# Kernel tuning notes

Hardware: AMD Instinct MI355X
Metric: run time of the kernel (lower is better)

## Reference

```python
import jax, jax.numpy as jnp
from jax import lax
import numpy as np


D_MODEL = 1024
BATCH = 32
SEQ = 2048
DEPTH = 2

HEAD_DIM = D_MODEL // 16
MIX_WIDTH = D_MODEL // 2
FOX_HEADS = MIX_WIDTH // HEAD_DIM
SWA_Q_HEADS = MIX_WIDTH // HEAD_DIM
SWA_KV_HEADS = 2
SWA_WINDOW = 128
MLSTM_HEADS = 4
MLSTM_HEAD_DIM = MIX_WIDTH // MLSTM_HEADS
CONV_WIDTH = 4
D_FF = 4 * D_MODEL
N_BRANCHES = 3
BLOCK = 128
ROPE_THETA = 10000.0
EPS = 1e-6

IN_SPLITS = (
    MIX_WIDTH, MIX_WIDTH, MIX_WIDTH, FOX_HEADS,
    SWA_Q_HEADS * HEAD_DIM, SWA_KV_HEADS * HEAD_DIM, SWA_KV_HEADS * HEAD_DIM,
    MIX_WIDTH, MIX_WIDTH, MIX_WIDTH, MLSTM_HEADS, MLSTM_HEADS, MIX_WIDTH,
    N_BRANCHES * D_MODEL,
)
IN_WIDTH = sum(IN_SPLITS)


def _rmsnorm(x, g):
    xf = x.astype(jnp.float32)
    y = xf * lax.rsqrt(jnp.mean(xf * xf, axis=-1, keepdims=True) + EPS)
    return (y * g.astype(jnp.float32)).astype(x.dtype)


def _rope_tables(seq, dim):
    inv = ROPE_THETA ** (-jnp.arange(0, dim, 2, dtype=jnp.float32) / dim)
    ang = jnp.arange(seq, dtype=jnp.float32)[:, None] * inv[None, :]
    return jnp.cos(ang), jnp.sin(ang)


def _rope(x, cos, sin):
    xf = x.astype(jnp.float32)
    x1, x2 = jnp.split(xf, 2, axis=-1)
    c = cos[None, :, None, :]
    s = sin[None, :, None, :]
    return jnp.concatenate([x1 * c - x2 * s, x1 * s + x2 * c], axis=-1).astype(x.dtype)


def _fox_attention(q, k, v, f_logit):
    B, S, H, Dh = q.shape
    nb = S // BLOCK
    scale = Dh ** -0.5
    c = jnp.cumsum(jax.nn.log_sigmoid(f_logit.astype(jnp.float32)), axis=1).transpose(0, 2, 1)
    qb = q.reshape(B, nb, BLOCK, H, Dh).transpose(1, 0, 2, 3, 4)
    cb = c.reshape(B, H, nb, BLOCK).transpose(2, 0, 1, 3)
    k_pos = jnp.arange(S)

    def one_block(args):
        i, qi, ci = args
        logits = jnp.einsum('bqhd,bshd->bhqs', qi, k, preferred_element_type=jnp.float32) * scale
        logits = logits + ci[..., :, None] - c[:, :, None, :]
        q_pos = i * BLOCK + jnp.arange(BLOCK)
        mask = k_pos[None, :] <= q_pos[:, None]
        p = jax.nn.softmax(jnp.where(mask, logits, -jnp.inf), axis=-1)
        return jnp.einsum('bhqs,bshd->bqhd', p.astype(v.dtype), v)

    out = lax.map(one_block, (jnp.arange(nb), qb, cb))
    return out.transpose(1, 0, 2, 3, 4).reshape(B, S, H * Dh)


def _swa_sink_attention(q, k, v, sinks):
    B, S, Hq, Dh = q.shape
    Hkv = k.shape[2]
    G = Hq // Hkv
    nb = S // BLOCK
    scale = Dh ** -0.5
    qb = q.reshape(B, nb, BLOCK, Hkv, G, Dh)

    def frame(t):
        tb = t.reshape(B, nb, BLOCK, Hkv, Dh)
        prev = jnp.pad(tb, ((0, 0), (1, 0), (0, 0), (0, 0), (0, 0)))[:, :-1]
        return jnp.concatenate([prev, tb], axis=2)

    kf, vf = frame(k), frame(v)
    logits = jnp.einsum('bnqhgd,bnkhd->bnhgqk', qb, kf, preferred_element_type=jnp.float32) * scale
    q_pos = jnp.arange(nb)[:, None, None] * BLOCK + jnp.arange(BLOCK)[None, :, None]
    k_pos = jnp.arange(nb)[:, None, None] * BLOCK - BLOCK + jnp.arange(2 * BLOCK)[None, None, :]
    mask = (k_pos <= q_pos) & (k_pos > q_pos - SWA_WINDOW) & (k_pos >= 0)
    logits = jnp.where(mask[None, :, None, None], logits, -jnp.inf)
    sink = jnp.broadcast_to(sinks.astype(jnp.float32).reshape(1, 1, Hkv, G, 1, 1), logits.shape[:-1] + (1,))
    p = jax.nn.softmax(jnp.concatenate([logits, sink], axis=-1), axis=-1)[..., :-1]
    out = jnp.einsum('bnhgqk,bnkhd->bnqhgd', p.astype(v.dtype), vf)
    return out.reshape(B, S, Hq * Dh)


def _causal_conv_silu(x, w, b):
    S = x.shape[1]
    W = w.shape[0]
    xp = jnp.pad(x, ((0, 0), (W - 1, 0), (0, 0)))
    y = b
    for j in range(W):
        y = y + xp[:, j:j + S] * w[j]
    return jax.nn.silu(y)


def _mlstm_chunkwise(q, k, v, i_logit, f_logit):
    B, S, H, Dh = q.shape
    L = BLOCK
    nc = S // L
    f32 = jnp.float32

    def chunks(t):
        return t.astype(f32).reshape(B, nc, L, H, -1).transpose(1, 0, 3, 2, 4)

    qc = chunks(q)
    kc = chunks(k) * (Dh ** -0.5)
    vc = chunks(v)
    ic = i_logit.astype(f32).reshape(B, nc, L, H).transpose(1, 0, 3, 2)
    bc = jnp.cumsum(jax.nn.log_sigmoid(f_logit.astype(f32)).reshape(B, nc, L, H).transpose(1, 0, 3, 2), axis=-1)
    causal = jnp.tril(jnp.ones((L, L), dtype=bool))

    def step(carry, xs):
        C, n, m = carry
        qi, ki, vi, ii, bi = xs
        a = bi + m[..., None]
        D = jnp.where(causal, bi[..., :, None] - bi[..., None, :] + ii[..., None, :], -jnp.inf)
        mt = jnp.maximum(a, jnp.max(D, axis=-1))
        w_inter = jnp.exp(a - mt)
        s = jnp.exp(D - mt[..., None]) * jnp.einsum('bhtd,bhsd->bhts', qi, ki)
        num = w_inter[..., None] * jnp.einsum('bhtd,bhde->bhte', qi, C) + jnp.einsum('bhts,bhse->bhte', s, vi)
        den = w_inter * jnp.einsum('bhtd,bhd->bht', qi, n) + jnp.sum(s, axis=-1)
        h = num / jnp.maximum(jnp.abs(den), jnp.exp(-mt))[..., None]
        bL = bi[..., -1]
        g = bL[..., None] - bi + ii
        m_new = jnp.maximum(bL + m, jnp.max(g, axis=-1))
        decay = jnp.exp(bL + m - m_new)
        wk = jnp.exp(g - m_new[..., None])
        C_new = decay[..., None, None] * C + jnp.einsum('bhs,bhsd,bhse->bhde', wk, ki, vi)
        n_new = decay[..., None] * n + jnp.einsum('bhs,bhsd->bhd', wk, ki)
        return (C_new, n_new, m_new), h

    init = (jnp.zeros((B, H, Dh, Dh), f32), jnp.zeros((B, H, Dh), f32), jnp.zeros((B, H), f32))
    _, hs = lax.scan(step, init, (qc, kc, vc, ic, bc))
    return hs.transpose(1, 0, 3, 2, 4).reshape(B, S, H, Dh)


def _hybrid_layer(x, cos, sin, norm_mix, w_in, fox_f_bias, fox_q_norm, fox_k_norm,
                  swa_q_norm, swa_k_norm, swa_sinks, conv_w, conv_b, mlstm_i_bias,
                  mlstm_f_bias, mlstm_out_norm, w_branch, w_out, norm_mlp, w_up, w_down):
    B, S, _ = x.shape
    h = _rmsnorm(x, norm_mix)
    u = jnp.einsum('bsd,de->bse', h, w_in)
    offsets = np.cumsum(IN_SPLITS)[:-1].tolist()
    fq, fk, fv, ff, sq, sk, sv, mq, mk, mv, mi, mf, mo, gl = jnp.split(u, offsets, axis=-1)

    def heads(t, n_heads):
        return t.reshape(B, S, n_heads, -1)

    y_fox = _fox_attention(_rmsnorm(heads(fq, FOX_HEADS), fox_q_norm),
                           _rmsnorm(heads(fk, FOX_HEADS), fox_k_norm),
                           heads(fv, FOX_HEADS), ff + fox_f_bias)
    sq = _rope(_rmsnorm(heads(sq, SWA_Q_HEADS), swa_q_norm), cos, sin)
    sk = _rope(_rmsnorm(heads(sk, SWA_KV_HEADS), swa_k_norm), cos, sin)
    y_swa = _swa_sink_attention(sq, sk, heads(sv, SWA_KV_HEADS), swa_sinks)
    qk = _causal_conv_silu(jnp.concatenate([mq, mk], axis=-1), conv_w, conv_b)
    mq, mk = jnp.split(qk, 2, axis=-1)
    hm = _mlstm_chunkwise(heads(mq, MLSTM_HEADS), heads(mk, MLSTM_HEADS), heads(mv, MLSTM_HEADS),
                          mi + mlstm_i_bias, mf + mlstm_f_bias)
    hm = _rmsnorm(hm, mlstm_out_norm.reshape(MLSTM_HEADS, MLSTM_HEAD_DIM)).reshape(B, S, MIX_WIDTH)
    y_mlstm = (hm * jax.nn.sigmoid(mo.astype(jnp.float32))).astype(x.dtype)

    gates = jax.nn.sigmoid(gl.reshape(B, S, N_BRANCHES, D_MODEL))
    merged = (gates[:, :, 0] * jnp.einsum('bsc,cd->bsd', y_fox, w_branch[0])
              + gates[:, :, 1] * jnp.einsum('bsc,cd->bsd', y_swa, w_branch[1])
              + gates[:, :, 2] * jnp.einsum('bsc,cd->bsd', y_mlstm, w_branch[2]))
    x = x + jnp.einsum('bsd,de->bse', merged, w_out)

    h2 = _rmsnorm(x, norm_mlp)
    act = jnp.square(jax.nn.relu(jnp.einsum('bsd,df->bsf', h2, w_up)))
    return x + jnp.einsum('bsf,fd->bsd', act, w_down)


def setup_inputs(seed: int = 0) -> dict:
    key = jax.random.key(seed)
    ks = jax.random.split(key, 20)
    f32 = jnp.float32
    nrm = lambda k, shape, s: jax.random.normal(k, shape, f32) * s
    gain = lambda k, shape: 1.0 + 0.05 * jax.random.normal(k, shape, f32)
    return {
        'x': nrm(ks[0], (BATCH, SEQ, D_MODEL), 1.0),
        'norm_mix': gain(ks[1], (DEPTH, D_MODEL)),
        'w_in': nrm(ks[2], (DEPTH, D_MODEL, IN_WIDTH), D_MODEL ** -0.5),
        'fox_f_bias': 3.0 + 0.5 * jax.random.normal(ks[3], (DEPTH, FOX_HEADS), f32),
        'fox_q_norm': gain(ks[4], (DEPTH, HEAD_DIM)),
        'fox_k_norm': gain(ks[5], (DEPTH, HEAD_DIM)),
        'swa_q_norm': gain(ks[6], (DEPTH, HEAD_DIM)),
        'swa_k_norm': gain(ks[7], (DEPTH, HEAD_DIM)),
        'swa_sinks': nrm(ks[8], (DEPTH, SWA_Q_HEADS), 0.5),
        'conv_w': nrm(ks[9], (DEPTH, CONV_WIDTH, 2 * MIX_WIDTH), CONV_WIDTH ** -0.5),
        'conv_b': nrm(ks[10], (DEPTH, 2 * MIX_WIDTH), 0.02),
        'mlstm_i_bias': nrm(ks[11], (DEPTH, MLSTM_HEADS), 0.1),
        'mlstm_f_bias': 3.0 + 0.5 * jax.random.normal(ks[12], (DEPTH, MLSTM_HEADS), f32),
        'mlstm_out_norm': gain(ks[13], (DEPTH, MIX_WIDTH)),
        'w_branch': nrm(ks[14], (DEPTH, N_BRANCHES, MIX_WIDTH, D_MODEL), MIX_WIDTH ** -0.5),
        'w_out': nrm(ks[15], (DEPTH, D_MODEL, D_MODEL), D_MODEL ** -0.5),
        'norm_mlp': gain(ks[16], (DEPTH, D_MODEL)),
        'w_up': nrm(ks[17], (DEPTH, D_MODEL, D_FF), D_MODEL ** -0.5),
        'w_down': nrm(ks[18], (DEPTH, D_FF, D_MODEL), D_FF ** -0.5),
    }


def reference(x, norm_mix, w_in, fox_f_bias, fox_q_norm, fox_k_norm, swa_q_norm, swa_k_norm,
              swa_sinks, conv_w, conv_b, mlstm_i_bias, mlstm_f_bias, mlstm_out_norm, w_branch,
              w_out, norm_mlp, w_up, w_down):
    S = x.shape[1]
    cos, sin = _rope_tables(S, HEAD_DIM)
    for l in range(DEPTH):
        x = _hybrid_layer(x, cos, sin, norm_mix[l], w_in[l], fox_f_bias[l], fox_q_norm[l],
                          fox_k_norm[l], swa_q_norm[l], swa_k_norm[l], swa_sinks[l], conv_w[l],
                          conv_b[l], mlstm_i_bias[l], mlstm_f_bias[l], mlstm_out_norm[l],
                          w_branch[l], w_out[l], norm_mlp[l], w_up[l], w_down[l])
    return x
```

## Files before the change

kernel.hip:

```cpp
#include <hip/hip_runtime.h>
#include <hip/hip_cooperative_groups.h>
#include <cstdio>
#include <cstdint>
#include <cmath>
namespace cg = cooperative_groups;
namespace pg8 {
#define PG8_LAS __attribute__((address_space(3)))
typedef unsigned short bf16_t;
typedef short bf16x8 __attribute__((ext_vector_type(8)));
typedef float f32x4 __attribute__((ext_vector_type(4)));
typedef unsigned u32x4 __attribute__((ext_vector_type(4)));
constexpr int BM = 256, BK = 64, HALF = 128, HTB = HALF * BK * 2  , STAGE_BYTES = 8 * HTB, NXCD = 8, WGM = 8;

__host__ __device__ __forceinline__ int lds_byte(int r, int c) { const int st = (r >> 4) * 2 + (c >> 5), rr = r & 15, cc = c & 31, ob = rr * 64 + cc * 2; return st * 1024 + (ob ^ (((ob >> 9) & 1) << 5)); }
__host__ __device__ __forceinline__ void stage_rc(int b, int& R, int& C) { const int st = b / 1024, sb = b % 1024, swz = sb ^ (((sb >> 9) & 1) << 5); R = (st >> 1) * 16 + swz / 64; C = (st & 1) * 32 + (swz % 64) / 2; }
__host__ __device__ __forceinline__ int perm32(int rho) { const int n = rho >> 4, i = rho & 15; return 8 * (i >> 2) + 4 * n + (i & 3); }

struct Unit { int pm, pn; };
struct Gemm { const bf16_t* A; const bf16_t* Bt; int M, N, K; };

struct StaticOrder {
    int nM, nN, nwg, G, c;
    __host__ __device__ void init(int M, int N, int G_, int c_) { nM = M / BM; nN = N / BM; nwg = nM * nN; G = G_; c = c_; }
    __host__ __device__ bool next(int i, Unit& u) const {
        const long L = (long)i * G + c; if (L >= nwg) return false;
        int wgid = (int)L; { const int q = nwg / NXCD, r = nwg % NXCD, xcd = wgid % NXCD, off = wgid / NXCD; wgid = (xcd < r ? xcd * (q + 1) : r * (q + 1) + (xcd - r) * q) + off; }
        const int nig = WGM * nN, gid = wgid / nig, fm = gid * WGM, gsz = (nM - fm) < WGM ? (nM - fm) : WGM;
        u.pm = fm + ((wgid % nig) % gsz); u.pn = (wgid % nig) / gsz; return true;
    }
    __device__ __forceinline__ void a_ready(const Unit&) const {}
    __device__ __forceinline__ void done(const Unit&) const {}
};


typedef unsigned u32x2 __attribute__((ext_vector_type(2)));
typedef float f32x2_t __attribute__((ext_vector_type(2)));
typedef __bf16 bf16x2_t __attribute__((ext_vector_type(2)));
__device__ __forceinline__ unsigned pk2(float lo, float hi) { f32x2_t v = {lo, hi}; bf16x2_t b = __builtin_convertvector(v, bf16x2_t); return __builtin_bit_cast(unsigned, b); }
__device__ __forceinline__ float bflo(unsigned w) { return __uint_as_float(w << 16); }
__device__ __forceinline__ float bfhi(unsigned w) { return __uint_as_float(w & 0xffff0000u); }
__device__ __forceinline__ float sigm(float x) { return __builtin_amdgcn_rcpf(1.f + __expf(-x)); }
__device__ __forceinline__ float rowscale(const float* rs, int row) {
    const f32x4* p = (const f32x4*)(rs + (size_t)row * 16);
    const f32x4 a = p[0], b = p[1], c = p[2], d = p[3];
    const float s = ((a[0] + a[1]) + (a[2] + a[3])) + ((b[0] + b[1]) + (b[2] + b[3])) + ((c[0] + c[1]) + (c[2] + c[3])) + ((d[0] + d[1]) + (d[2] + d[3]));
    return rsqrtf(s * (1.f / 1024.f) + 1e-6f);
}
struct EpiA {
    static constexpr bool PERM = true, AFTER_DRAIN = false;
    int mode, sub; const float* rs; bf16_t* out; int ldo; float* sg; const bf16_t* gate; int ldg; float* tmp;
    __device__ __forceinline__ void operator()(const f32x4 (&acc)[2][2][4][2], const Unit& u, int wr, int wc, int fr, int fq) const {
        const int row0 = u.pm * BM + wr * 64 + fr, colb = u.pn * BM + wc * 32 + 8 * fq;
        float rsv8[2][4];
        if (mode != 1) {
            f32x4 part[2][4];
#pragma unroll
            for (int ai = 0; ai < 2; ++ai)
#pragma unroll
                for (int m = 0; m < 4; ++m) part[ai][m] = *(const f32x4*)(rs + (size_t)(row0 + ai * HALF + m * 16) * 16 + 4 * fq);
#pragma unroll
            for (int ai = 0; ai < 2; ++ai)
#pragma unroll
                for (int m = 0; m < 4; ++m) { float sp = (part[ai][m][0] + part[ai][m][1]) + (part[ai][m][2] + part[ai][m][3]); sp += __shfl_xor(sp, 16); sp += __shfl_xor(sp, 32); rsv8[ai][m] = rsqrtf(sp * (1.f / 1024.f) + 1e-6f); }
        } else {
#pragma unroll
            for (int ai = 0; ai < 2; ++ai)
#pragma unroll
                for (int m = 0; m < 4; ++m) rsv8[ai][m] = 1.f;
        }
#pragma unroll
        for (int ai = 0; ai < 2; ++ai)
#pragma unroll
            for (int m = 0; m < 4; ++m) {
                const int row = row0 + ai * HALF + m * 16;
                const float rsv = rsv8[ai][m];
#pragma unroll
                for (int bj = 0; bj < 2; ++bj) {
                    const int col = colb + bj * HALF;
                    f32x4 v0 = acc[ai][bj][m][0] * rsv, v1 = acc[ai][bj][m][1] * rsv;
                    if (mode == 0) {
                        if (u.pn == 29) {
                            if (bj == 0 && wc == 0 && fq < 2) { float* q = sg + (size_t)row * 16 + 8 * fq; *(f32x4*)q = v0; *(f32x4*)(q + 4) = v1; }
                        } else {
                            if (u.pn >= 17) {
#pragma unroll
                                for (int e = 0; e < 4; ++e) { v0[e] = sigm(v0[e]); v1[e] = sigm(v1[e]); }
                            }
                            u32x4 w; w.x = pk2(v0[0], v0[1]); w.y = pk2(v0[2], v0[3]); w.z = pk2(v1[0], v1[1]); w.w = pk2(v1[2], v1[3]);
                            *(u32x4*)(out + (size_t)row * ldo + col) = w;
                        }
                    } else if (mode == 1) {
                        const u32x4 g = *(const u32x4*)(gate + (size_t)row * ldg + col);
                        f32x4 p0 = {v0[0] * bflo(g.x), v0[1] * bfhi(g.x), v0[2] * bflo(g.y), v0[3] * bfhi(g.y)};
                        f32x4 p1 = {v1[0] * bflo(g.z), v1[1] * bfhi(g.z), v1[2] * bflo(g.w), v1[3] * bfhi(g.w)};
                        float* tp = tmp + (size_t)row * 1024 + col;
                        if (sub == 0) { *(f32x4*)tp = p0; *(f32x4*)(tp + 4) = p1; }
                        else if (sub == 1) { *(f32x4*)tp = *(const f32x4*)tp + p0; *(f32x4*)(tp + 4) = *(const f32x4*)(tp + 4) + p1; }
                        else { p0 = p0 + *(const f32x4*)tp; p1 = p1 + *(const f32x4*)(tp + 4);
                            u32x4 w; w.x = pk2(p0[0], p0[1]); w.y = pk2(p0[2], p0[3]); w.z = pk2(p1[0], p1[1]); w.w = pk2(p1[2], p1[3]);
                            *(u32x4*)(out + (size_t)row * ldo + col) = w; }
                    } else {
#pragma unroll
                        for (int e = 0; e < 4; ++e) { const float a = fmaxf(v0[e], 0.f), b = fmaxf(v1[e], 0.f); v0[e] = a * a; v1[e] = b * b; }
                        u32x4 w; w.x = pk2(v0[0], v0[1]); w.y = pk2(v0[2], v0[3]); w.z = pk2(v1[0], v1[1]); w.w = pk2(v1[2], v1[3]);
                        *(u32x4*)(out + (size_t)row * ldo + col) = w;
                    }
                }
            }
    }
};
struct EpiB {
    static constexpr bool PERM = false, AFTER_DRAIN = false;
    const float* resid; float* out; bf16_t* xb; float* rs;
    __device__ __forceinline__ void operator()(const f32x4 (&acc)[2][2][4][2], const Unit& u, int wr, int wc, int fr, int fq) const {
        const int row0 = u.pm * BM + wr * 64 + fr, colb = u.pn * BM + wc * 32 + 4 * fq;
#pragma unroll
        for (int ai = 0; ai < 2; ++ai)
#pragma unroll
            for (int m = 0; m < 4; ++m) {
                const int row = row0 + ai * HALF + m * 16; float ss = 0.f;
#pragma unroll
                for (int bj = 0; bj < 2; ++bj)
#pragma unroll
                    for (int n = 0; n < 2; ++n) {
                        const size_t off = (size_t)row * 1024 + colb + bj * HALF + n * 16;
                        const f32x4 x = *(const f32x4*)(resid + off) + acc[ai][bj][m][n];
                        *(f32x4*)(out + off) = x;
                        u32x2 w; w.x = pk2(x[0], x[1]); w.y = pk2(x[2], x[3]); *(u32x2*)(xb + off) = w;
                        ss += (x[0] * x[0] + x[1] * x[1]) + (x[2] * x[2] + x[3] * x[3]);
                    }
                ss += __shfl_xor(ss, 16); ss += __shfl_xor(ss, 32);
                if (fq == 0) rs[(size_t)row * 16 + u.pn * 4 + wc] = ss;
            }
    }
};

struct EpiM {
    static constexpr bool PERM = true, AFTER_DRAIN = false;
    int nM; bf16_t* out; const bf16_t* gate; int ldg; float* tmp;
    __device__ __forceinline__ void operator()(const f32x4 (&acc)[2][2][4][2], const Unit& u, int wr, int wc, int fr, int fq) const {
        const int sub = u.pn >> 2, pm = u.pm - sub * nM, pn = u.pn & 3;
        const int row0 = pm * BM + wr * 64 + fr, colb = pn * BM + wc * 32 + 8 * fq;
        const bf16_t* gb = gate + sub * 1024;
#pragma unroll
        for (int ai = 0; ai < 2; ++ai)
#pragma unroll
            for (int m = 0; m < 4; ++m) {
                const int row = row0 + ai * HALF + m * 16;
#pragma unroll
                for (int bj = 0; bj < 2; ++bj) {
                    const int col = colb + bj * HALF;
                    const f32x4 v0 = acc[ai][bj][m][0], v1 = acc[ai][bj][m][1];
                    const u32x4 g = *(const u32x4*)(gb + (size_t)row * ldg + col);
                    f32x4 p0 = {v0[0] * bflo(g.x), v0[1] * bfhi(g.x), v0[2] * bflo(g.y), v0[3] * bfhi(g.y)};
                    f32x4 p1 = {v1[0] * bflo(g.z), v1[1] * bfhi(g.z), v1[2] * bflo(g.w), v1[3] * bfhi(g.w)};
                    float* tp = tmp + (size_t)row * 1024 + col;
                    if (sub == 0) { *(f32x4*)tp = p0; *(f32x4*)(tp + 4) = p1; }
                    else if (sub == 1) { *(f32x4*)tp = *(const f32x4*)tp + p0; *(f32x4*)(tp + 4) = *(const f32x4*)(tp + 4) + p1; }
                    else { p0 = p0 + *(const f32x4*)tp; p1 = p1 + *(const f32x4*)(tp + 4);
                        u32x4 w; w.x = pk2(p0[0], p0[1]); w.y = pk2(p0[2], p0[3]); w.z = pk2(p1[0], p1[1]); w.w = pk2(p1[2], p1[3]);
                        *(u32x4*)(out + (size_t)row * 1024 + col) = w; }
                }
            }
    }
};
struct DiagOrder {
    StaticOrder S; int nM;
    __host__ __device__ void init(int M, int N, int G_, int c_) { S.init(M, N, G_, c_); nM = M / BM; }
    __host__ __device__ bool next(int i, Unit& u) const { Unit v; if (!S.next(i / 3, v)) return false; const int b = i % 3; u.pm = b * nM + v.pm; u.pn = b * 4 + v.pn; return true; }
    __device__ __forceinline__ void a_ready(const Unit&) const {}
    __device__ __forceinline__ void done(const Unit&) const {}
};

template <class Epi, class Sched, bool ALIGN_EPI = false, bool SP2 = false>
__device__ __forceinline__ void gemm_phase(PG8_LAS unsigned char* lds, const Gemm g, const Sched& S, const Epi& E) {
    int tid_ = threadIdx.x; asm volatile("" : "+v"(tid_));
    const int tid = tid_, wid = __builtin_amdgcn_readfirstlane(tid >> 6), lane = tid & 63, wr = wid >> 2, wc = wid & 3, fr = lane & 15, fq = lane >> 4;
    const int K = g.K, nt = K / BK;
    unsigned voffA[2], voffB[2];
#pragma unroll
    for (int i = 0; i < 2; ++i) { int R, C; stage_rc(tid * 16 + i * 8192, R, C); const int Rb = Epi::PERM ? ((R & ~31) + perm32(R & 31)) : R;
        voffA[i] = (unsigned)(R * K + C) * 2u; voffB[i] = (unsigned)(Rb * K + C) * 2u; }
    const size_t kstep = (size_t)(BK * 2);
    const size_t hstep = (size_t)HALF * K * 2;
    const size_t tstep = 2 * hstep;
    const unsigned ldsw = (unsigned)wid * 1024u;
    const int aoff = lds_byte(wr * 64 + fr, fq * 8), boff = lds_byte(wc * 32 + fr, fq * 8);
#define PG8_SA(b, h) (((b) * 2 + (h)) * HTB)
#define PG8_SB(b, h) ((4 + (b) * 2 + (h)) * HTB)
#define PG8_STAGE(bufoff, gbase, voff) do { _Pragma("unroll") for (int _i = 0; _i < 2; ++_i) \
        __builtin_amdgcn_global_load_lds((const unsigned*)((const char*)(gbase) + (voff)[_i]), (PG8_LAS unsigned*)(lds + (bufoff) + ldsw + _i * 8192), 16, 0, 0); } while (0)
#define PG8_LDA(dst, b, h) do { _Pragma("unroll") for (int m = 0; m < 4; ++m) _Pragma("unroll") for (int k = 0; k < 2; ++k) dst[m][k] = *(const PG8_LAS bf16x8*)(lds + PG8_SA(b, h) + aoff + m * 2048 + k * 1024); } while (0)
#define PG8_LDB(dst, b, h) do { _Pragma("unroll") for (int n = 0; n < 2; ++n) _Pragma("unroll") for (int k = 0; k < 2; ++k) dst[n][k] = *(const PG8_LAS bf16x8*)(lds + PG8_SB(b, h) + boff + n * 2048 + k * 1024); } while (0)
#define PG8_MMA(ai, bj, At, Bt) do { __builtin_amdgcn_s_setprio(1); _Pragma("unroll") for (int m = 0; m < 4; ++m) _Pragma("unroll") for (int n = 0; n < 2; ++n) _Pragma("unroll") for (int k = 0; k < 2; ++k) \
        acc[ai][bj][m][n] = __builtin_amdgcn_mfma_f32_16x16x32_bf16(Bt[n][k], At[m][k], acc[ai][bj][m][n], 0, 0, 0); __builtin_amdgcn_s_setprio(0); } while (0)
#define PG8_WAIT_V(n) asm volatile("s_waitcnt vmcnt(" #n ")" ::: "memory")
#define PG8_WAIT_L(n) asm volatile("s_waitcnt lgkmcnt(" #n ")" ::: "memory")
#define PG8_BAR __builtin_amdgcn_s_barrier()
#define PG8_SCHED __builtin_amdgcn_sched_barrier(0)
    Unit cur, nxt; int ui = 0;
    if (!S.next(0, cur)) return;
    f32x4 acc[2][2][4][2];
#pragma unroll
    for (int a = 0; a < 2; ++a)
#pragma unroll
        for (int b = 0; b < 2; ++b)
#pragma unroll
            for (int m = 0; m < 4; ++m)
#pragma unroll
                for (int n = 0; n < 2; ++n) acc[a][b][m][n] = (f32x4){0.f, 0.f, 0.f, 0.f};
    bf16x8 At[4][2], B0[2][2], B1[2][2];
    const char* cA = (const char*)g.A + (size_t)cur.pm * tstep; const char* cB = (const char*)g.Bt + (size_t)cur.pn * tstep;
    S.a_ready(cur);
    if constexpr (SP2) {
        PG8_STAGE(PG8_SB(0, 0), cB, voffB); PG8_STAGE(PG8_SB(0, 1), cB + hstep, voffB); PG8_STAGE(PG8_SA(0, 0), cA, voffA); PG8_STAGE(PG8_SA(0, 1), cA + hstep, voffA);
        if (wr == 1) PG8_BAR;
        PG8_WAIT_V(2); PG8_BAR;
        PG8_STAGE(PG8_SB(1, 0), cB + kstep, voffB); PG8_STAGE(PG8_SA(1, 0), cA + kstep, voffA); PG8_STAGE(PG8_SB(1, 1), cB + hstep + kstep, voffB);
        PG8_WAIT_V(6); PG8_BAR;
    } else {
        PG8_STAGE(PG8_SB(0, 0), cB, voffB); PG8_STAGE(PG8_SA(0, 0), cA, voffA); PG8_STAGE(PG8_SB(0, 1), cB + hstep, voffB); PG8_STAGE(PG8_SA(0, 1), cA + hstep, voffA);
        if (wr == 1) PG8_BAR;
        PG8_WAIT_V(4); PG8_BAR;
        PG8_STAGE(PG8_SB(1, 0), cB + kstep, voffB); PG8_STAGE(PG8_SA(1, 0), cA + kstep, voffA); PG8_STAGE(PG8_SB(1, 1), cB + hstep + kstep, voffB);
        PG8_WAIT_V(6); PG8_BAR;
    }
    for (;;) {
        const bool has_next = S.next(ui + 1, nxt);
        const char* nA = has_next ? (const char*)g.A + (size_t)nxt.pm * tstep : cA; const char* nB = has_next ? (const char*)g.Bt + (size_t)nxt.pn * tstep : cB;
        for (int t = 0; t < nt; t += 2) {
            const bool last = (t == nt - 2);
            const char* a1 = cA + (size_t)(t + 1) * kstep;
            const char* a2 = last ? nA : cA + (size_t)(t + 2) * kstep; const char* b2 = last ? nB : cB + (size_t)(t + 2) * kstep;
            const char* a3 = a2 + kstep; const char* b3 = b2 + kstep;
            if (last && has_next) S.a_ready(nxt);
            if constexpr (SP2) {
            PG8_LDB(B0, 0, 0); PG8_LDB(B1, 0, 1); PG8_SCHED; PG8_LDA(At, 0, 0); PG8_STAGE(PG8_SA(1, 1), a1 + hstep, voffA);
            PG8_WAIT_V(8); PG8_WAIT_L(0); PG8_BAR; PG8_MMA(0, 0, At, B0); PG8_MMA(0, 1, At, B1); PG8_BAR; PG8_SCHED;
            PG8_LDA(At, 0, 1); PG8_STAGE(PG8_SB(0, 0), b2, voffB); PG8_STAGE(PG8_SB(0, 1), b2 + hstep, voffB); PG8_STAGE(PG8_SA(0, 0), a2, voffA);
            PG8_WAIT_V(8); PG8_WAIT_L(0); PG8_BAR; PG8_MMA(1, 0, At, B0); PG8_MMA(1, 1, At, B1); PG8_BAR; PG8_SCHED;
            PG8_LDB(B0, 1, 0); PG8_LDB(B1, 1, 1); PG8_SCHED; PG8_LDA(At, 1, 0); PG8_STAGE(PG8_SA(0, 1), a2 + hstep, voffA);
            PG8_WAIT_V(8); PG8_WAIT_L(0); PG8_BAR; PG8_MMA(0, 0, At, B0); PG8_MMA(0, 1, At, B1); PG8_BAR; PG8_SCHED;
            PG8_LDA(At, 1, 1); PG8_STAGE(PG8_SB(1, 0), b3, voffB); PG8_STAGE(PG8_SB(1, 1), b3 + hstep, voffB); PG8_STAGE(PG8_SA(1, 0), a3, voffA);
            PG8_WAIT_V(8); PG8_WAIT_L(0); PG8_BAR; PG8_MMA(1, 0, At, B0); PG8_MMA(1, 1, At, B1); PG8_BAR; PG8_SCHED;
            } else {
            PG8_LDB(B0, 0, 0); PG8_SCHED; PG8_LDA(At, 0, 0); PG8_STAGE(PG8_SA(1, 1), a1 + hstep, voffA);
            PG8_WAIT_L(8); PG8_BAR; PG8_WAIT_L(0); PG8_MMA(0, 0, At, B0); PG8_BAR; PG8_SCHED;
            PG8_LDB(B1, 0, 1); PG8_STAGE(PG8_SB(0, 0), b2, voffB);
            PG8_BAR; PG8_WAIT_L(0); PG8_MMA(0, 1, At, B1); PG8_BAR;
            PG8_LDA(At, 0, 1); PG8_STAGE(PG8_SA(0, 0), a2, voffA);
            PG8_BAR; PG8_WAIT_L(0); PG8_MMA(1, 0, At, B0); PG8_BAR; PG8_SCHED;
            PG8_STAGE(PG8_SB(0, 1), b2 + hstep, voffB);
            PG8_WAIT_V(6); PG8_BAR; PG8_MMA(1, 1, At, B1); PG8_BAR;
            PG8_LDB(B0, 1, 0); PG8_SCHED; PG8_LDA(At, 1, 0); PG8_STAGE(PG8_SA(0, 1), a2 + hstep, voffA);
            PG8_WAIT_L(8); PG8_BAR; PG8_WAIT_L(0); PG8_MMA(0, 0, At, B0); PG8_BAR; PG8_SCHED;
            PG8_LDB(B1, 1, 1); PG8_STAGE(PG8_SB(1, 0), b3, voffB);
            PG8_BAR; PG8_WAIT_L(0); PG8_MMA(0, 1, At, B1); PG8_BAR;
            PG8_LDA(At, 1, 1); PG8_STAGE(PG8_SA(1, 0), a3, voffA);
            PG8_BAR; PG8_WAIT_L(0); PG8_MMA(1, 0, At, B0); PG8_BAR; PG8_SCHED;
            PG8_STAGE(PG8_SB(1, 1), b3 + hstep, voffB);
            PG8_WAIT_V(6); PG8_BAR; PG8_MMA(1, 1, At, B1); PG8_BAR;
            }
        }
        if constexpr (ALIGN_EPI) { if (wr == 0) PG8_BAR; }
        if constexpr (!Epi::AFTER_DRAIN) { E(acc, cur, wr, wc, fr, fq); S.done(cur); }
        if (!has_next) break;
#pragma unroll
        for (int a = 0; a < 2; ++a)
#pragma unroll
            for (int b = 0; b < 2; ++b)
#pragma unroll
                for (int m = 0; m < 4; ++m)
#pragma unroll
                    for (int n = 0; n < 2; ++n) acc[a][b][m][n] = (f32x4){0.f, 0.f, 0.f, 0.f};
        cur = nxt; cA = nA; cB = nB; ++ui;
        if constexpr (ALIGN_EPI) { if (wr == 1) PG8_BAR; }
    }
    PG8_WAIT_V(0);
    if constexpr (!ALIGN_EPI) { if (wr == 0) PG8_BAR; }
    PG8_BAR;
    if constexpr (Epi::AFTER_DRAIN) { E.fused(acc, cur, wr, wc, fr, fq, lds, wid, lane); S.done(cur); }
#undef PG8_SA
#undef PG8_SB
#undef PG8_STAGE
#undef PG8_LDA
#undef PG8_LDB
#undef PG8_MMA
#undef PG8_WAIT_V
#undef PG8_WAIT_L
#undef PG8_BAR
#undef PG8_SCHED
}
}

#define LAS __attribute__((address_space(3)))
typedef unsigned short bf16_t;
typedef short bf16x8 __attribute__((ext_vector_type(8)));
typedef float f32x4 __attribute__((ext_vector_type(4)));
typedef float f32x2 __attribute__((ext_vector_type(2)));
typedef float f32x16 __attribute__((ext_vector_type(16)));
typedef unsigned u32x4 __attribute__((ext_vector_type(4)));
typedef unsigned u32x2 __attribute__((ext_vector_type(2)));
using pg8::pk2; using pg8::bflo; using pg8::bfhi; using pg8::sigm;

constexpr int NB = 32, SEQ = 2048, DM = 1024, DEPTH = 2, INW = 7440, NINP = 7680, LDU = 7424, FF = 4096;
constexpr int NG = 2, BG = NB / NG, MG = BG * SEQ;
constexpr float LOG2E = 1.4426950408889634f, EPS = 1e-6f;
constexpr int NWAVES = 8, NTHR = 512;
constexpr int LDS_BYTES = 131072 + 1024;

constexpr int UC_FQ = 0, UC_FK = 512, UC_FV = 1024, UC_SQ = 1536, UC_SK = 2048, UC_SV = 2176, UC_MQ = 2304, UC_MK = 2816, UC_MV = 3328, UC_MO = 3840, UC_G = 4352;

constexpr size_t al(size_t x) { return (x + 255) & ~(size_t)255; }
constexpr size_t O_WIN = 0;
constexpr size_t O_WB = O_WIN + al((size_t)DEPTH * NINP * DM * 2);
constexpr size_t O_WOUT = O_WB + al((size_t)DEPTH * 3 * DM * 512 * 2);
constexpr size_t O_WUP = O_WOUT + al((size_t)DEPTH * DM * DM * 2);
constexpr size_t O_WDN = O_WUP + al((size_t)DEPTH * FF * DM * 2);
constexpr size_t O_ROPE = O_WDN + al((size_t)DEPTH * DM * FF * 2);
constexpr size_t O_PAR = O_ROPE + al((size_t)SEQ * 32 * 2 * 4);
constexpr int PAR_FFB = 0, PAR_FQN = 16, PAR_FKN = 144, PAR_SQN = 272, PAR_SKN = 400, PAR_SINK = 528, PAR_CW = 544, PAR_CB = 8736, PAR_IB = 10784, PAR_FB = 10792, PAR_ON = 10800, PAR_N = 11824;
constexpr size_t O_XB = O_PAR + al((size_t)PAR_N * 4);
constexpr size_t O_RS = O_XB + al((size_t)MG * DM * 2);
constexpr size_t O_U = O_RS + al((size_t)MG * 16 * 4);
constexpr size_t O_SG = O_U + al((size_t)MG * LDU * 2);
constexpr size_t O_FC = O_SG + al((size_t)MG * 16 * 4);
constexpr size_t O_MP = O_FC + al((size_t)BG * 8 * SEQ * 4);
constexpr size_t O_ME = O_MP + al((size_t)BG * 4 * SEQ * 4);
constexpr size_t O_MBT = O_ME + al((size_t)BG * 4 * SEQ * 4);
constexpr size_t O_MCH = O_MBT + al((size_t)BG * 4 * SEQ * 4);
constexpr size_t O_FQN = O_MCH + al((size_t)BG * 4 * 16 * 4 * 4);
constexpr size_t O_FKN = O_FQN + (size_t)MG * 512 * 2;
constexpr size_t O_FVT = O_FKN + (size_t)MG * 512 * 2;
constexpr size_t O_SQR = O_FVT + (size_t)MG * 512 * 2;
constexpr size_t O_TMP = O_FQN;
constexpr size_t O_SKR = O_SQR + (size_t)MG * 512 * 2;
constexpr size_t O_SVT = O_SKR + (size_t)MG * 128 * 2;
constexpr size_t O_MQC = O_SVT + (size_t)MG * 128 * 2;
constexpr size_t O_MKC = O_MQC + (size_t)MG * 512 * 2;
constexpr size_t O_MRG = O_MQC;
constexpr size_t O_KT = O_MKC + (size_t)MG * 512 * 2;
constexpr size_t O_MVT = O_KT + (size_t)MG * 512 * 2;
constexpr size_t O_DN = O_MVT + (size_t)MG * 512 * 2;
constexpr size_t O_CT = O_KT;
constexpr size_t O_NN = O_DN + al((size_t)BG * 4 * 16 * 128 * 4);
constexpr size_t O_Y = O_NN + al((size_t)BG * 4 * 16 * 128 * 4);
constexpr size_t O_DCT = O_Y + (size_t)2 * MG * 512 * 2;
constexpr size_t O_BAR = O_Y + (size_t)3 * MG * 512 * 2;
constexpr size_t WS_NEED = O_BAR + 16384;
static_assert((size_t)BG * 4 * 16 * 16384 * 2 == (size_t)MG * 512 * 2, "DCT overlays Y2; CT overlays KT");
static_assert((size_t)MG * FF * 2 <= (size_t)MG * LDU * 2, "ACT overlays U");

struct KP { const float* in[19]; float* out; unsigned char* ws; int ph_lo, ph_hi; };

__device__ __forceinline__ float wave_sum(float v) {
#pragma unroll
    for (int o = 1; o < 64; o <<= 1) v += __shfl_xor(v, o);
    return v;
}
__device__ __forceinline__ float logsig(float x) { return fminf(x, 0.f) - log1pf(__expf(-fabsf(x))); }
#define LDSW() asm volatile("s_waitcnt lgkmcnt(0)" ::: "memory")

__device__ __forceinline__ int win_srccol(int n) {
    if (n < 1536) return n; if (n < 3840) return n + 8; if (n < 7424) return n + 16; if (n < 7432) return n - 7424 + 1536; if (n < 7440) return n - 7432 + 3848; return -1;
}
template <bool REMAP>
__device__ __forceinline__ void tr_item(const float* W, int K, int N, const float* kscale, bf16_t* WT, int item, int nblk, LAS float* scr, int lane) {
    const int kb = item / nblk, nb = item % nblk, k0 = 64 * kb, n0 = 32 * nb;
    const int nd = n0 + (lane & 31); const int ns = REMAP ? win_srccol(nd) : nd;
#pragma unroll 8
    for (int i = 0; i < 32; ++i) { const int kk = 2 * i + (lane >> 5); float v = 0.f; if (ns >= 0) v = W[(size_t)(k0 + kk) * N + ns]; if (kscale) v *= kscale[k0 + kk]; scr[kk * 33 + (lane & 31)] = v; }
    LDSW();
    const int c = lane & 7;
#pragma unroll
    for (int j = 0; j < 4; ++j) { const int n = (lane >> 3) + 8 * j; const LAS float* s = scr + (8 * c) * 33 + n;
        u32x4 o; o.x = pk2(s[0 * 33], s[1 * 33]); o.y = pk2(s[2 * 33], s[3 * 33]); o.z = pk2(s[4 * 33], s[5 * 33]); o.w = pk2(s[6 * 33], s[7 * 33]);
        *(u32x4*)(WT + (size_t)(n0 + n) * K + k0 + 8 * c) = o; }
    LDSW();
}
__device__ __forceinline__ void phase_p0(const KP& p, unsigned char* ws, LAS unsigned char* lds, int gw, int NWV, int wave, int lane) {
    LAS float* scr = (LAS float*)(lds + wave * 16384);
    const float *norm_mix = p.in[1], *w_in = p.in[2], *w_branch = p.in[14], *w_out = p.in[15], *norm_mlp = p.in[16], *w_up = p.in[17], *w_down = p.in[18];
    constexpr int PER = 3840 + 768 + 512 + 2048 + 2048;
    for (int it = gw; it < DEPTH * PER; it += NWV) {
        const int l = it / PER; int r = it % PER;
        if (r < 3840) { tr_item<true>(w_in + (size_t)l * DM * INW, DM, INW, norm_mix + l * DM, (bf16_t*)(ws + O_WIN) + (size_t)l * NINP * DM, r, 240, scr, lane); continue; } r -= 3840;
        if (r < 768) { const int b = r / 256; tr_item<false>(w_branch + (size_t)(l * 3 + b) * 512 * DM, 512, DM, nullptr, (bf16_t*)(ws + O_WB) + (size_t)(l * 3 + b) * DM * 512, r % 256, 32, scr, lane); continue; } r -= 768;
        if (r < 512) { tr_item<false>(w_out + (size_t)l * DM * DM, DM, DM, nullptr, (bf16_t*)(ws + O_WOUT) + (size_t)l * DM * DM, r, 32, scr, lane); continue; } r -= 512;
        if (r < 2048) { tr_item<false>(w_up + (size_t)l * DM * FF, DM, FF, norm_mlp + l * DM, (bf16_t*)(ws + O_WUP) + (size_t)l * FF * DM, r, 128, scr, lane); continue; } r -= 2048;
        tr_item<false>(w_down + (size_t)l * FF * DM, FF, DM, nullptr, (bf16_t*)(ws + O_WDN) + (size_t)l * DM * FF, r, 32, scr, lane);
    }
    { float* par = (float*)(ws + O_PAR); const int t0 = gw * 64 + lane, ts = NWV * 64;
      for (int e = t0; e < 16; e += ts) { par[PAR_FFB + e] = p.in[3][e]; par[PAR_SINK + e] = p.in[8][e]; }
      for (int e = t0; e < 128; e += ts) { par[PAR_FQN + e] = p.in[4][e]; par[PAR_FKN + e] = p.in[5][e]; par[PAR_SQN + e] = p.in[6][e]; par[PAR_SKN + e] = p.in[7][e]; }
      for (int e = t0; e < 8192; e += ts) par[PAR_CW + e] = p.in[9][e];
      for (int e = t0; e < 2048; e += ts) par[PAR_CB + e] = p.in[10][e];
      for (int e = t0; e < 8; e += ts) { par[PAR_IB + e] = p.in[11][e]; par[PAR_FB + e] = p.in[12][e]; }
      for (int e = t0; e < 1024; e += ts) par[PAR_ON + e] = p.in[13][e]; }
    float* rope = (float*)(ws + O_ROPE);
    for (int e = gw * 64 + lane; e < SEQ * 32; e += NWV * 64) {
        const int pos = e >> 5, i = e & 31;
        const float inv = powf(10000.f, -(float)(2 * i) / 64.f), ang = (float)pos * inv;
        rope[2 * e] = cosf(ang); rope[2 * e + 1] = sinf(ang);
    }
}
__device__ __forceinline__ void phase_x0(const float* x, bf16_t* XB, float* RS, int gw, int NWV, int lane) {
    for (int row = gw; row < MG; row += NWV) {
        const f32x4* xr = (const f32x4*)(x + (size_t)row * DM) + lane;
        f32x4 v[4]; float s = 0.f;
#pragma unroll
        for (int j = 0; j < 4; ++j) { v[j] = xr[64 * j]; s += (v[j][0] * v[j][0] + v[j][1] * v[j][1]) + (v[j][2] * v[j][2] + v[j][3] * v[j][3]); }
        s = wave_sum(s);
        u32x2* o = (u32x2*)(XB + (size_t)row * DM) + lane;
#pragma unroll
        for (int j = 0; j < 4; ++j) { u32x2 w; w.x = pk2(v[j][0], v[j][1]); w.y = pk2(v[j][2], v[j][3]); o[64 * j] = w; }
        if (lane < 16) RS[(size_t)row * 16 + lane] = (lane == 0) ? s : 0.f;
    }
}
__device__ __forceinline__ void gate_scan_item(unsigned char* ws, int l, int it, int lane) {
    const float* par = (const float*)(ws + O_PAR); const float* SG = (const float*)(ws + O_SG);
    if (it < BG * 8) {
        const int b = it >> 3, h = it & 7; const float bias = par[PAR_FFB + l * 8 + h];
        const float* src = SG + ((size_t)b * SEQ + lane * 32) * 16 + h;
        float tot = 0.f;
#pragma unroll 4
        for (int j = 0; j < 32; ++j) tot += logsig(src[j * 16] + bias);
        float x = tot;
// ... 469 lines not shown
        }
}

#define XB_TMO      128
#define XB_XCNT(j)  (256  + 64 * (j))
#define XB_XSUB(j)  (1280 + 64 * (j))
#define XB_XGEN(j)  (2304 + 64 * (j))
#define XB_TOP      3328
#define XB_TOPGEN   3392
#define XCD_BAR_WORDS 3456
#define XB_SPIN_CAP (1u << 18)

__device__ __forceinline__ unsigned xb_ld(unsigned* p)              { return __hip_atomic_load(p, __ATOMIC_RELAXED, __HIP_MEMORY_SCOPE_AGENT); }
__device__ __forceinline__ unsigned xb_add(unsigned* p, unsigned v) { return __hip_atomic_fetch_add(p, v, __ATOMIC_RELAXED, __HIP_MEMORY_SCOPE_AGENT); }
__device__ __forceinline__ unsigned xb_xcc_id() { return (unsigned)__builtin_amdgcn_s_getreg((3 << 11) | 20) & 0xFu; }
#define XB_SPIN(cond, bar) do { unsigned _sp = 0; while (cond) { __builtin_amdgcn_s_sleep(1); \
    if ((++_sp & 255u) == 0u) { if (xb_ld(&(bar)[XB_TMO])) break; if (_sp > XB_SPIN_CAP) { atomicAdd(&(bar)[XB_TMO], 1u); break; } } } } while (0)

struct XcdBarrier {
    unsigned* bar; unsigned x;
    volatile LAS unsigned* st;
};

__device__ __forceinline__ XcdBarrier xcd_barrier_post(unsigned* bar, volatile LAS unsigned* st) {
    XcdBarrier b; b.bar = bar; b.x = xb_xcc_id(); b.st = st;
    if (threadIdx.x == 0) (void)xb_add(&bar[XB_XCNT(b.x)], 1u);
    return b;
}
__device__ __forceinline__ void xcd_barrier_complete(unsigned* bar, unsigned x, unsigned& nloc, unsigned& nx) {
    const unsigned G = gridDim.x * gridDim.y * gridDim.z;
    unsigned sum, cnt, mine, sp = 0u;
    for (;;) {
        sum = 0u; cnt = 0u; mine = 0u;
#pragma unroll
        for (unsigned j = 0; j < 16; ++j) { const unsigned c = xb_ld(&bar[XB_XCNT(j)]); sum += c; cnt += (c > 0u) ? 1u : 0u; mine = (j == x) ? c : mine; }
        if (sum == G) break;
        __builtin_amdgcn_s_sleep(1);
        if ((++sp & 255u) == 0u) { if (xb_ld(&bar[XB_TMO])) break; if (sp > XB_SPIN_CAP) { atomicAdd(&bar[XB_TMO], 1u); break; } }
    }
    nloc = mine > 0u ? mine : 1u; nx = cnt > 0u ? cnt : 1u;
}

__device__ __forceinline__ void xcd_barrier(const XcdBarrier& b) {
    asm volatile("s_waitcnt vmcnt(0)" ::: "memory");
    __syncthreads();
    if (threadIdx.x == 0) {
        unsigned* bar = b.bar;
        __builtin_amdgcn_s_waitcnt(0);
        unsigned nloc = b.st[0], nx = b.st[1];
        if (nloc == 0u) { xcd_barrier_complete(bar, b.x, nloc, nx); b.st[0] = nloc; b.st[1] = nx; }
        const unsigned old = xb_add(&bar[XB_XSUB(b.x)], 1u);
        const unsigned gen = old / nloc;
        if (old + 1u == (gen + 1u) * nloc) {
            __builtin_amdgcn_fence(__ATOMIC_RELEASE, "agent");
            asm volatile("s_waitcnt vmcnt(0)" ::: "memory");
            const unsigned og = xb_add(&bar[XB_TOP], 1u);
            const unsigned tg = og / nx;
            if (og + 1u == (tg + 1u) * nx) xb_add(&bar[XB_TOPGEN], 1u);
            else XB_SPIN(xb_ld(&bar[XB_TOPGEN]) == tg, bar);
            __builtin_amdgcn_fence(__ATOMIC_ACQUIRE, "agent");
            xb_add(&bar[XB_XGEN(b.x)], 1u);
            asm volatile("s_waitcnt vmcnt(0)" ::: "memory");
        } else {
            XB_SPIN(xb_ld(&bar[XB_XGEN(b.x)]) == gen, bar);
            __builtin_amdgcn_fence(__ATOMIC_ACQUIRE, "agent");
            asm volatile("s_waitcnt vmcnt(0)" ::: "memory");
        }
    }
    __syncthreads();
}


__global__ void __launch_bounds__(NTHR, 2) fwd_kernel(KP p) {
    extern __shared__ __attribute__((aligned(16))) unsigned char lds_raw[];
    LAS unsigned char* lds = (LAS unsigned char*)lds_raw;
    cg::grid_group grid = cg::this_grid();
    const int tid = threadIdx.x, lane0 = tid & 63, wave = __builtin_amdgcn_readfirstlane(tid >> 6);
    const int G = gridDim.x, gw0 = blockIdx.x * NWAVES + wave, NWV = G * NWAVES, NT = G * NTHR;
    unsigned char* ws0 = p.ws;
    volatile LAS unsigned* MISC = (volatile LAS unsigned*)(lds + 131072);
    if (tid < 64) MISC[tid] = 0u;
    __syncthreads();
    XcdBarrier bar = xcd_barrier_post((unsigned*)(ws0 + O_BAR), MISC + 8);
#ifndef PM
#define PM 0xFFFF
#endif
#ifndef PROBE_ID
#define PROBE_ID -1
#define PROBE_REP 1
#endif
#ifndef PM4
#define PM4 7
#endif
#define XB ((bf16_t*)(ws + O_XB))
#define RS ((float*)(ws + O_RS))
#define U ((bf16_t*)(ws + O_U))
    for (int pc = p.ph_lo; pc < p.ph_hi; ++pc) {
        int id = 0, g = 0, l = 0;
        if (pc > 0) { const int q_ = pc - 1, r_ = q_ % (1 + DEPTH * 9); g = q_ / (1 + DEPTH * 9); if (r_ == 0) id = 1; else { l = (r_ - 1) / 9; id = 2 + (r_ - 1) % 9; } }
        const size_t goff = (size_t)g * MG * DM;
        const int nrep = (PROBE_ID == id) ? PROBE_REP : 1;
        for (int rep_ = 0; rep_ < nrep; ++rep_) {
            size_t zo_ = 0; int lane = lane0, gw = gw0; asm volatile("" : "+s"(zo_), "+v"(lane), "+s"(gw));
            unsigned char* ws = p.ws + zo_;
            const int gtid = gw * 64 + lane; (void)gtid;
            if (!((PM >> id) & 1)) continue;
            switch (id) {
    case 0: { phase_p0(p, ws, lds, gw, NWV, wave, lane); } break;

        case 1: { phase_x0(p.in[0] + goff, XB, RS, gw, NWV, lane); } break;
            case 2: { {
                pg8::Gemm gm{XB, (const bf16_t*)(ws + O_WIN) + (size_t)l * NINP * DM, MG, NINP, DM}; pg8::StaticOrder S; S.init(MG, NINP, G, (int)blockIdx.x);
                pg8::EpiA E{0, 0, RS, U, LDU, (float*)(ws + O_SG), nullptr, 0, nullptr};
                pg8::gemm_phase<pg8::EpiA, pg8::StaticOrder, true, true>(lds, gm, S, E);
            } } break;
            case 3: { {
                constexpr int N_SCAN = BG * 12, N_HN3 = 3 * (MG / 8), N_HK = MG / 32, N_ST = 34 * (MG / 64);
                const int sw = (wave == 7 && (int)blockIdx.x < N_SCAN) ? (int)blockIdx.x : -1;
                if (sw >= 0) { for (int it = sw; it < N_SCAN; it += G) gate_scan_item(ws, l, it, lane); }
                else {
                    const int nscanw = (N_SCAN < G ? N_SCAN : G);
                    const int wi = (int)blockIdx.x < nscanw ? (int)blockIdx.x * 7 + wave : nscanw * 7 + ((int)blockIdx.x - nscanw) * 8 + wave;
                    const int nw = NWV - nscanw;
                    for (int it = wi; it < N_HN3 + N_HK + N_ST; it += nw) {
                        if (it < N_HN3) headnorm_item(ws, l, it % 3, it / 3, lane);
                        else if (it < N_HN3 + N_HK) headnorm_item(ws, l, 3, it - N_HN3, lane);
                        else stream_item(ws, l, it - N_HN3 - N_HK, lane);
                    }
                }
            } } break;
            case 4: { {
                if (PM4 & 1) for (int it = gw; it < BG * 4 * 16 * 4; it += NWV) m1_item(ws, it, lane);
                __syncthreads();
                if (PM4 & 2) for (int it = (int)blockIdx.x; it < BG * 8 * 4; it += G) {
                    const int b = it >> 5, h = (it >> 2) & 7, jp = it & 3;
                    const bf16_t* Q = (const bf16_t*)(ws + O_FQN) + (size_t)b * SEQ * 512 + h * 64; const bf16_t* K = (const bf16_t*)(ws + O_FKN) + (size_t)b * SEQ * 512 + h * 64;
                    const bf16_t* VT = (const bf16_t*)(ws + O_FVT) + (size_t)(b * 8 + h) * 64 * SEQ; const float* C = (const float*)(ws + O_FC) + (size_t)(b * 8 + h) * SEQ;
                    bf16_t* Y = (bf16_t*)(ws + O_Y) + (size_t)b * SEQ * 512 + h * 64;
                    attn_block<false>(lds, Q, K, 512, VT, C, 0.f, Y, 8 * (7 - jp) + wave, 0, 8 * (7 - jp) + 7, wave, lane);
                    attn_block<false>(lds, Q, K, 512, VT, C, 0.f, Y, 8 * jp + wave, 0, 8 * jp + 7, wave, lane);
                }
                if (PM4 & 4) for (int it = (int)blockIdx.x; it < BG * 2 * 32; it += G) {
                    const int b = it >> 6, hk = (it >> 5) & 1, u = it & 31, hq = hk * 4 + (wave & 3), qt = 2 * u + (wave >> 2);
                    const bf16_t* Q = (const bf16_t*)(ws + O_SQR) + (size_t)b * SEQ * 512 + hq * 64; const bf16_t* K = (const bf16_t*)(ws + O_SKR) + (size_t)b * SEQ * 128 + hk * 64;
                    const bf16_t* VT = (const bf16_t*)(ws + O_SVT) + (size_t)(b * 2 + hk) * 64 * SEQ;
                    bf16_t* Y = (bf16_t*)(ws + O_Y) + (size_t)MG * 512 + (size_t)b * SEQ * 512 + hq * 64;
                    attn_block<true>(lds, Q, K, 128, VT, nullptr, ((const float*)(ws + O_PAR))[PAR_SINK + l * 8 + hq] * LOG2E, Y, qt, (2 * u > 4 ? 2 * u - 4 : 0), 2 * u + 1, wave, lane);
                }
            } } break;
            case 5: { phase_m2(ws, gtid, NT); } break;
            case 6: { { for (int it = gw; it < BG * 4 * 16 * 4; it += NWV) m3_item(ws, l, it, lane); } } break;
            case 7: { {
                pg8::Gemm gm{(const bf16_t*)(ws + O_Y), (const bf16_t*)(ws + O_WB) + (size_t)l * 3 * DM * 512, 3 * MG, 3 * DM, 512}; pg8::DiagOrder S; S.init(MG, DM, G, (int)blockIdx.x);
                pg8::EpiM E{MG / 256, (bf16_t*)(ws + O_MRG), U + UC_G, LDU, (float*)(ws + O_TMP)};
                pg8::gemm_phase<pg8::EpiM, pg8::DiagOrder, true, true>(lds, gm, S, E);
            } } break;
            case 8: { {
                pg8::Gemm gm{(const bf16_t*)(ws + O_MRG), (const bf16_t*)(ws + O_WOUT) + (size_t)l * DM * DM, MG, DM, DM}; pg8::StaticOrder S; S.init(MG, DM, G, (int)blockIdx.x);
                pg8::EpiB E{(l == 0 ? p.in[0] : (const float*)p.out) + goff, p.out + goff, XB, RS};
                pg8::gemm_phase<pg8::EpiB, pg8::StaticOrder, true, true>(lds, gm, S, E);
            } } break;
            case 9: { {
                pg8::Gemm gm{XB, (const bf16_t*)(ws + O_WUP) + (size_t)l * FF * DM, MG, FF, DM}; pg8::StaticOrder S; S.init(MG, FF, G, (int)blockIdx.x);
                pg8::EpiA E{2, 0, RS, U  , FF, nullptr, nullptr, 0, nullptr};
                pg8::gemm_phase<pg8::EpiA, pg8::StaticOrder, true, true>(lds, gm, S, E);
            } } break;
            case 10: { {
                pg8::Gemm gm{U  , (const bf16_t*)(ws + O_WDN) + (size_t)l * DM * FF, MG, DM, FF}; pg8::StaticOrder S; S.init(MG, DM, G, (int)blockIdx.x);
                pg8::EpiB E{(const float*)p.out + goff, p.out + goff, XB, RS};
                pg8::gemm_phase<pg8::EpiB, pg8::StaticOrder, true, true>(lds, gm, S, E);
            } } break;
            default: break;
            }
        }
        if (pc + 1 < p.ph_hi) { if (pc == 0) grid.sync(); else xcd_barrier(bar); }
    }
}
constexpr int N_PHASES = 1 + NG * (1 + DEPTH * 9);

#ifndef MK_MULTI
#define MK_MULTI 0
#endif
extern "C" void kernel_launch(void* const* d_in, const int* in_sizes, int n_in, void* d_out, int out_size, void* d_ws, size_t ws_size, hipStream_t stream) {
    static int grid = 0;
    if (grid == 0) {
        if (n_in != 19 || out_size != NB * SEQ * DM || ws_size < WS_NEED) { fprintf(stderr, "kernel_launch: unexpected problem (n_in %d out %d ws %zu need %zu)\n", n_in, out_size, ws_size, (size_t)WS_NEED); grid = -1; return; }
        int dev = 0, cus = 0, per_cu = 0;
        hipGetDevice(&dev); hipDeviceGetAttribute(&cus, hipDeviceAttributeMultiprocessorCount, dev);
        if (hipFuncSetAttribute((const void*)fwd_kernel, hipFuncAttributeMaxDynamicSharedMemorySize, LDS_BYTES) != hipSuccess) { fprintf(stderr, "kernel_launch: hipFuncSetAttribute failed\n"); grid = -1; return; }
        hipOccupancyMaxActiveBlocksPerMultiprocessor(&per_cu, (const void*)fwd_kernel, NTHR, LDS_BYTES);
        (void)hipGetLastError();
        if (per_cu < 1) { fprintf(stderr, "kernel_launch: occupancy query says %d blocks per CU\n", per_cu); per_cu = 1; }
        grid = cus;
    }
    if (grid < 0) return;
    if (hipMemsetAsync((char*)d_ws + O_BAR, 0, 16384, stream) != hipSuccess) { fprintf(stderr, "kernel_launch: memset failed\n"); return; }
    KP a{};
    for (int i = 0; i < 19; ++i) a.in[i] = (const float*)d_in[i];
    a.out = (float*)d_out; a.ws = (unsigned char*)d_ws;
#if MK_MULTI
    for (int ph = 0; ph < N_PHASES; ++ph) { a.ph_lo = ph; a.ph_hi = ph + 1; hipLaunchKernelGGL(fwd_kernel, dim3(grid), dim3(NTHR), LDS_BYTES, stream, a); }
#else
    a.ph_lo = 0; a.ph_hi = N_PHASES;
    void* args[] = {&a};
    hipError_t e = hipLaunchCooperativeKernel((const void*)fwd_kernel, dim3(grid), dim3(NTHR), args, LDS_BYTES, stream);
    if (e != hipSuccess) fprintf(stderr, "kernel_launch: cooperative launch failed: %s (grid %d)\n", hipGetErrorString(e), grid);
#endif
}
```

Baseline: 8.166 ms.

## Keep branch-merge accumulators in registers via gate-ratio rescaling instead of fp32 scratch

```diff
diff --git a/kernel.hip b/kernel.hip
--- a/kernel.hip
+++ b/kernel.hip
@@ -48,6 +48,7 @@
 }
 struct EpiA {
     static constexpr bool PERM = true, AFTER_DRAIN = false;
+    static __device__ __forceinline__ bool keeps(const Unit&) { return false; }
     int mode, sub; const float* rs; bf16_t* out; int ldo; float* sg; const bf16_t* gate; int ldg; float* tmp;
     __device__ __forceinline__ void operator()(const f32x4 (&acc)[2][2][4][2], const Unit& u, int wr, int wc, int fr, int fq) const {
         const int row0 = u.pm * BM + wr * 64 + fr, colb = u.pn * BM + wc * 32 + 8 * fq;
@@ -111,6 +112,7 @@
 };
 struct EpiB {
     static constexpr bool PERM = false, AFTER_DRAIN = false;
+    static __device__ __forceinline__ bool keeps(const Unit&) { return false; }
     const float* resid; float* out; bf16_t* xb; float* rs;
     __device__ __forceinline__ void operator()(const f32x4 (&acc)[2][2][4][2], const Unit& u, int wr, int wc, int fr, int fq) const {
         const int row0 = u.pm * BM + wr * 64 + fr, colb = u.pn * BM + wc * 32 + 4 * fq;
@@ -137,31 +139,37 @@
 
 struct EpiM {
     static constexpr bool PERM = true, AFTER_DRAIN = false;
-    int nM; bf16_t* out; const bf16_t* gate; int ldg; float* tmp;
-    __device__ __forceinline__ void operator()(const f32x4 (&acc)[2][2][4][2], const Unit& u, int wr, int wc, int fr, int fq) const {
+    static __device__ __forceinline__ bool keeps(const Unit& u) { return (u.pn >> 2) != 2; }
+    int nM; bf16_t* out; const bf16_t* gate; int ldg;
+    __device__ __forceinline__ void operator()(const f32x4 (&acc_)[2][2][4][2], const Unit& u, int wr, int wc, int fr, int fq) const {
+        f32x4 (&acc)[2][2][4][2] = const_cast<f32x4 (&)[2][2][4][2]>(acc_);
         const int sub = u.pn >> 2, pm = u.pm - sub * nM, pn = u.pn & 3;
         const int row0 = pm * BM + wr * 64 + fr, colb = pn * BM + wc * 32 + 8 * fq;
         const bf16_t* gb = gate + sub * 1024;
 #pragma unroll
         for (int ai = 0; ai < 2; ++ai)
 #pragma unroll
-            for (int m = 0; m < 4; ++m) {
-                const int row = row0 + ai * HALF + m * 16;
+            for (int m = 0; m < 4; ++m)
 #pragma unroll
                 for (int bj = 0; bj < 2; ++bj) {
-                    const int col = colb + bj * HALF;
-                    const f32x4 v0 = acc[ai][bj][m][0], v1 = acc[ai][bj][m][1];
-                    const u32x4 g = *(const u32x4*)(gb + (size_t)row * ldg + col);
-                    f32x4 p0 = {v0[0] * bflo(g.x), v0[1] * bfhi(g.x), v0[2] * bflo(g.y), v0[3] * bfhi(g.y)};
-                    f32x4 p1 = {v1[0] * bflo(g.z), v1[1] * bfhi(g.z), v1[2] * bflo(g.w), v1[3] * bfhi(g.w)};
-                    float* tp = tmp + (size_t)row * 1024 + col;
-                    if (sub == 0) { *(f32x4*)tp = p0; *(f32x4*)(tp + 4) = p1; }
-                    else if (sub == 1) { *(f32x4*)tp = *(const f32x4*)tp + p0; *(f32x4*)(tp + 4) = *(const f32x4*)(tp + 4) + p1; }
-                    else { p0 = p0 + *(const f32x4*)tp; p1 = p1 + *(const f32x4*)(tp + 4);
-                        u32x4 w; w.x = pk2(p0[0], p0[1]); w.y = pk2(p0[2], p0[3]); w.z = pk2(p1[0], p1[1]); w.w = pk2(p1[2], p1[3]);
-                        *(u32x4*)(out + (size_t)row * 1024 + col) = w; }
+                    const size_t goff = (size_t)(row0 + ai * HALF + m * 16) * ldg + colb + bj * HALF;
+                    const u32x4 g = *(const u32x4*)(gb + goff);
+                    float f[8] = {bflo(g.x), bfhi(g.x), bflo(g.y), bfhi(g.y), bflo(g.z), bfhi(g.z), bflo(g.w), bfhi(g.w)};
+#pragma unroll
+                    for (int e = 0; e < 8; ++e) f[e] = fmaxf(f[e], 1e-30f);
+                    if (sub != 2) {
+                        const u32x4 gn = *(const u32x4*)(gb + 1024 + goff);
+                        const float d[8] = {bflo(gn.x), bfhi(gn.x), bflo(gn.y), bfhi(gn.y), bflo(gn.z), bfhi(gn.z), bflo(gn.w), bfhi(gn.w)};
+#pragma unroll
+                        for (int e = 0; e < 8; ++e) f[e] = f[e] * __builtin_amdgcn_rcpf(fmaxf(d[e], 1e-30f));
+                    }
+                    f32x4& v0 = acc[ai][bj][m][0]; f32x4& v1 = acc[ai][bj][m][1];
+                    v0[0] *= f[0]; v0[1] *= f[1]; v0[2] *= f[2]; v0[3] *= f[3]; v1[0] *= f[4]; v1[1] *= f[5]; v1[2] *= f[6]; v1[3] *= f[7];
+                    if (sub == 2) {
+                        u32x4 w; w.x = pk2(v0[0], v0[1]); w.y = pk2(v0[2], v0[3]); w.z = pk2(v1[0], v1[1]); w.w = pk2(v1[2], v1[3]);
+                        *(u32x4*)(out + (size_t)(row0 + ai * HALF + m * 16) * 1024 + colb + bj * HALF) = w;
+                    }
                 }
-            }
     }
 };
 struct DiagOrder {
@@ -265,6 +273,7 @@
         if constexpr (ALIGN_EPI) { if (wr == 0) PG8_BAR; }
         if constexpr (!Epi::AFTER_DRAIN) { E(acc, cur, wr, wc, fr, fq); S.done(cur); }
         if (!has_next) break;
+        if (!Epi::keeps(cur)) {
 #pragma unroll
         for (int a = 0; a < 2; ++a)
 #pragma unroll
@@ -273,6 +282,7 @@
                 for (int m = 0; m < 4; ++m)
 #pragma unroll
                     for (int n = 0; n < 2; ++n) acc[a][b][m][n] = (f32x4){0.f, 0.f, 0.f, 0.f};
+        }
         cur = nxt; cA = nA; cB = nB; ++ui;
         if constexpr (ALIGN_EPI) { if (wr == 1) PG8_BAR; }
     }
@@ -1048,7 +1058,7 @@
             case 6: { { for (int it = gw; it < BG * 4 * 16 * 4; it += NWV) m3_item(ws, l, it, lane); } } break;
             case 7: { {
                 pg8::Gemm gm{(const bf16_t*)(ws + O_Y), (const bf16_t*)(ws + O_WB) + (size_t)l * 3 * DM * 512, 3 * MG, 3 * DM, 512}; pg8::DiagOrder S; S.init(MG, DM, G, (int)blockIdx.x);
-                pg8::EpiM E{MG / 256, (bf16_t*)(ws + O_MRG), U + UC_G, LDU, (float*)(ws + O_TMP)};
+                pg8::EpiM E{MG / 256, (bf16_t*)(ws + O_MRG), U + UC_G, LDU};
                 pg8::gemm_phase<pg8::EpiM, pg8::DiagOrder, true, true>(lds, gm, S, E);
             } } break;
             case 8: { {
```

New measurement: 7.898 ms. 1.03x faster.
